# Optimization experiments

Hardware: AMD Instinct MI355X
Metric: run time of the kernel (lower is better)

The kernel has to match this reference:

```python
"""Hybrid bidirectional encoder layer (Hymba-style parallel head groups) applied to two request batches with shared weights.

Per layer (pre-RMSNorm, plain residual adds):
  x = x + 0.5 * SwiGLU_1(rmsnorm(x))                      # macaron first half-step FFN
  h = rmsnorm(x); p = h @ w_in                              # ONE combined input projection
  p -> [A: q(8 heads) k,v(2 kv heads)] [B: q,k,v (8 heads)]
  A: windowed GQA (+-128 tokens) with learned per-head sink logit, banded blocks
  B: LongNet dilated attention, branches (w,d) = (128,1),(512,4),(2048,16), keys gathered by stride,
     branches merged per position/head weighted by their softmax denominators
  x = x + w_out @ concat(rmsnorm(A), rmsnorm(B))            # ONE output projection
  x = x + 0.5 * SwiGLU_2(rmsnorm(x))                      # macaron second half-step FFN
final rmsnorm.
Inputs: x_prompt (BATCH, SEQ, D_MODEL), x_sample (DEC_BATCH, DEC_SEQ, D_MODEL), weights.
Outputs: (y_prompt (BATCH, SEQ, D_MODEL), y_sample (DEC_BATCH, DEC_SEQ, D_MODEL)).
"""
import jax, jax.numpy as jnp
from jax import lax

D_MODEL = 1024
BATCH = 16
SEQ = 4096
DEPTH = 1
DEC_BATCH = 8
DEC_SEQ = 4096

HEAD_DIM = 64
N_MIX_HEADS = D_MODEL // HEAD_DIM
A_Q_HEADS = N_MIX_HEADS // 2
A_KV_HEADS = 2
A_GROUP = A_Q_HEADS // A_KV_HEADS
A_HALF_WINDOW = 128
A_BLOCK = 128
B_HEADS = N_MIX_HEADS - A_Q_HEADS
B_PAIRS = ((128, 1), (512, 4), (2048, 16))
B_BLOCK = 64
A_WIDTH = A_Q_HEADS * HEAD_DIM
A_KV_WIDTH = A_KV_HEADS * HEAD_DIM
B_WIDTH = B_HEADS * HEAD_DIM
IN_WIDTH = A_WIDTH + 2 * A_KV_WIDTH + 3 * B_WIDTH
MIX_WIDTH = A_WIDTH + B_WIDTH
D_FF = ((8 * D_MODEL // 3 + 255) // 256) * 256
ROPE_THETA = 500000.0
ROPE_DIM = HEAD_DIM // 4
NORM_EPS = 1e-6
NEG_INF = -1e30


def rmsnorm(x, g):
    xf = x.astype(jnp.float32)
    y = xf * lax.rsqrt(jnp.mean(xf * xf, axis=-1, keepdims=True) + NORM_EPS) * g.astype(jnp.float32)
    return y.astype(x.dtype)


def swiglu(x, w_gate, w_up, w_down):
    return (jax.nn.silu(x @ w_gate) * (x @ w_up)) @ w_down


def partial_rotary(x, pos):
    half = ROPE_DIM // 2
    inv = jnp.power(jnp.float32(ROPE_THETA), -jnp.arange(half, dtype=jnp.float32) * (2.0 / ROPE_DIM))
    ang = pos.astype(jnp.float32)[:, None] * inv[None, :]
    cos = jnp.cos(ang)[None, :, None, :]
    sin = jnp.sin(ang)[None, :, None, :]
    xf = x.astype(jnp.float32)
    x1, x2, rest = xf[..., :half], xf[..., half:ROPE_DIM], xf[..., ROPE_DIM:]
    out = jnp.concatenate([x1 * cos - x2 * sin, x2 * cos + x1 * sin, rest], axis=-1)
    return out.astype(x.dtype)


def banded_attention(q, k, v, half_window, block, sink=None):
    """Bidirectional sliding-window attention |i-j| <= half_window in banded blocks.
    q: (N, L, Hkv, G, Dh); k, v: (N, L, Hkv, Dh); sink: (Hkv, G) or None.
    Returns o (N, L, Hkv, G, Dh) and log-sum-exp of the scores (N, L, Hkv, G)."""
    n, L, hk, g, dh = q.shape
    nb = -(-L // block)
    Lp = nb * block
    q = jnp.pad(q, ((0, 0), (0, Lp - L), (0, 0), (0, 0), (0, 0)))
    kv_pad = ((0, 0), (block, block + Lp - L), (0, 0), (0, 0))
    k = jnp.pad(k, kv_pad)
    v = jnp.pad(v, kv_pad)
    qb = q.reshape(n, nb, block, hk, g, dh)

    def windows(t):
        return jnp.concatenate(
            [t[:, i * block:i * block + Lp].reshape(n, nb, block, hk, dh) for i in range(3)], axis=2)

    kb, vb = windows(k), windows(v)
    qpos = jnp.arange(nb)[:, None] * block + jnp.arange(block)[None, :]
    kpos = (jnp.arange(nb)[:, None] - 1) * block + jnp.arange(3 * block)[None, :]
    mask = (jnp.abs(kpos[:, None, :] - qpos[:, :, None]) <= half_window) & \
        ((kpos >= 0) & (kpos < L))[:, None, :]
    s = jnp.einsum('nbqhgd,nbkhd->nbhgqk', qb, kb, preferred_element_type=jnp.float32) * (dh ** -0.5)
    s = jnp.where(mask[None, :, None, None], s, NEG_INF)
    m = jnp.max(s, axis=-1)
    if sink is not None:
        sink_f = sink.astype(jnp.float32)[:, :, None]
        m = jnp.maximum(m, sink_f)
    e = jnp.exp(s - m[..., None])
    denom = jnp.sum(e, axis=-1)
    if sink is not None:
        denom = denom + jnp.exp(sink_f - m)
    p = (e / denom[..., None]).astype(v.dtype)
    o = jnp.einsum('nbhgqk,nbkhd->nbqhgd', p, vb).reshape(n, Lp, hk, g, dh)[:, :L]
    lse = (m + jnp.log(denom)).transpose(0, 1, 4, 2, 3).reshape(n, Lp, hk, g)[:, :L]
    return o, lse


def dilated_attention(q, k, v):
    """LongNet mixture of dilations, bidirectional. q, k, v: (N, S, H, Dh) -> (N, S, H, Dh)."""
    n, S, h, dh = q.shape
    outs, lses = [], []
    for window, d in B_PAIRS:
        hw = window // (2 * d)
        L = S // d

        def to_sub(t):
            return t.reshape(n, L, d, h, dh).transpose(0, 2, 1, 3, 4).reshape(n * d, L, h, dh)

        o, lse = banded_attention(to_sub(q)[:, :, :, None], to_sub(k), to_sub(v), hw, B_BLOCK)
        outs.append(o[:, :, :, 0].reshape(n, d, L, h, dh).transpose(0, 2, 1, 3, 4).reshape(n, S, h, dh))
        lses.append(lse[..., 0].reshape(n, d, L, h).transpose(0, 2, 1, 3).reshape(n, S, h))
    alpha = jax.nn.softmax(jnp.stack(lses, axis=0), axis=0)
    return jnp.einsum('gnsh,gnshd->nshd', alpha.astype(q.dtype), jnp.stack(outs, axis=0))


def token_mixer(h, w_in, a_sink, a_out_norm, b_out_norm, w_out):
    n, S, _ = h.shape
    pos = jnp.arange(S)
    proj = h @ w_in
    cuts = [A_WIDTH, A_WIDTH + A_KV_WIDTH, A_WIDTH + 2 * A_KV_WIDTH,
            A_WIDTH + 2 * A_KV_WIDTH + B_WIDTH, A_WIDTH + 2 * A_KV_WIDTH + 2 * B_WIDTH]
    aq, ak, av, bq, bk, bv = jnp.split(proj, cuts, axis=-1)
    aq = partial_rotary(aq.reshape(n, S, A_Q_HEADS, HEAD_DIM), pos).reshape(n, S, A_KV_HEADS, A_GROUP, HEAD_DIM)
    ak = partial_rotary(ak.reshape(n, S, A_KV_HEADS, HEAD_DIM), pos)
    av = av.reshape(n, S, A_KV_HEADS, HEAD_DIM)
    oa, _ = banded_attention(aq, ak, av, A_HALF_WINDOW, A_BLOCK, sink=a_sink)
    oa = oa.reshape(n, S, A_WIDTH)
    bq = partial_rotary(bq.reshape(n, S, B_HEADS, HEAD_DIM), pos)
    bk = partial_rotary(bk.reshape(n, S, B_HEADS, HEAD_DIM), pos)
    bv = bv.reshape(n, S, B_HEADS, HEAD_DIM)
    ob = dilated_attention(bq, bk, bv).reshape(n, S, B_WIDTH)
    merged = jnp.concatenate([rmsnorm(oa, a_out_norm), rmsnorm(ob, b_out_norm)], axis=-1)
    return merged @ w_out


def trunk(x, ffn1_norm, ffn1_w_gate, ffn1_w_up, ffn1_w_down, mix_norm, w_in, a_sink,
          a_out_norm, b_out_norm, w_out, ffn2_norm, ffn2_w_gate, ffn2_w_up, ffn2_w_down, final_norm):
    for l in range(DEPTH):
        x = x + 0.5 * swiglu(rmsnorm(x, ffn1_norm[l]), ffn1_w_gate[l], ffn1_w_up[l], ffn1_w_down[l])
        x = x + token_mixer(rmsnorm(x, mix_norm[l]), w_in[l], a_sink[l], a_out_norm[l], b_out_norm[l], w_out[l])
        x = x + 0.5 * swiglu(rmsnorm(x, ffn2_norm[l]), ffn2_w_gate[l], ffn2_w_up[l], ffn2_w_down[l])
    return rmsnorm(x, final_norm)


def setup_inputs(seed: int = 0) -> dict:
    key = jax.random.key(seed)
    ks = jax.random.split(key, 20)
    f32 = jnp.float32

    def w(k, shape, fan_in):
        return jax.random.normal(k, shape, f32) * (fan_in ** -0.5)

    def gain(k, shape):
        return 1.0 + 0.02 * jax.random.normal(k, shape, f32)

    return {
        'x_prompt': jax.random.normal(ks[0], (BATCH, SEQ, D_MODEL), f32),
        'x_sample': jax.random.normal(ks[1], (DEC_BATCH, DEC_SEQ, D_MODEL), f32),
        'ffn1_norm': gain(ks[2], (DEPTH, D_MODEL)),
        'ffn1_w_gate': w(ks[3], (DEPTH, D_MODEL, D_FF), D_MODEL),
        'ffn1_w_up': w(ks[4], (DEPTH, D_MODEL, D_FF), D_MODEL),
        'ffn1_w_down': w(ks[5], (DEPTH, D_FF, D_MODEL), D_FF),
        'mix_norm': gain(ks[6], (DEPTH, D_MODEL)),
        'w_in': w(ks[7], (DEPTH, D_MODEL, IN_WIDTH), D_MODEL),
        'a_sink': jax.random.normal(ks[8], (DEPTH, A_KV_HEADS, A_GROUP), f32),
        'a_out_norm': gain(ks[9], (DEPTH, A_WIDTH)),
        'b_out_norm': gain(ks[10], (DEPTH, B_WIDTH)),
        'w_out': w(ks[11], (DEPTH, MIX_WIDTH, D_MODEL), MIX_WIDTH),
        'ffn2_norm': gain(ks[12], (DEPTH, D_MODEL)),
        'ffn2_w_gate': w(ks[13], (DEPTH, D_MODEL, D_FF), D_MODEL),
        'ffn2_w_up': w(ks[14], (DEPTH, D_MODEL, D_FF), D_MODEL),
        'ffn2_w_down': w(ks[15], (DEPTH, D_FF, D_MODEL), D_FF),
        'final_norm': gain(ks[16], (D_MODEL,)),
    }


def reference(x_prompt, x_sample, ffn1_norm, ffn1_w_gate, ffn1_w_up, ffn1_w_down, mix_norm, w_in,
              a_sink, a_out_norm, b_out_norm, w_out, ffn2_norm, ffn2_w_gate, ffn2_w_up, ffn2_w_down,
              final_norm):
    y_prompt = trunk(x_prompt, ffn1_norm, ffn1_w_gate, ffn1_w_up, ffn1_w_down, mix_norm, w_in, a_sink,
                     a_out_norm, b_out_norm, w_out, ffn2_norm, ffn2_w_gate, ffn2_w_up, ffn2_w_down, final_norm)
    y_sample = trunk(x_sample, ffn1_norm, ffn1_w_gate, ffn1_w_up, ffn1_w_down, mix_norm, w_in, a_sink,
                     a_out_norm, b_out_norm, w_out, ffn2_norm, ffn2_w_gate, ffn2_w_up, ffn2_w_down, final_norm)
    return (y_prompt, y_sample)
```

## Files before the change

kernel.hip:

```cpp
#include <hip/hip_runtime.h>
#include <hip/hip_cooperative_groups.h>
#include <cstdio>
#include <cstdint>
namespace cg = cooperative_groups;
namespace pg8 {
#define PG8_LAS __attribute__((address_space(3)))
typedef unsigned short bf16_t;
typedef short bf16x8 __attribute__((ext_vector_type(8)));
typedef float f32x4 __attribute__((ext_vector_type(4)));
typedef unsigned u32x4 __attribute__((ext_vector_type(4)));
constexpr int BM = 256, BK = 64, HALF = 128, HTB = HALF * BK * 2  , STAGE_BYTES = 8 * HTB, NXCD = 8, WGM = 8;

__host__ __device__ __forceinline__ int lds_byte(int r, int c) { const int st = (r >> 4) * 2 + (c >> 5), rr = r & 15, cc = c & 31, ob = rr * 64 + cc * 2; return st * 1024 + (ob ^ (((ob >> 9) & 1) << 5)); }
__host__ __device__ __forceinline__ void stage_rc(int b, int& R, int& C) { const int st = b / 1024, sb = b % 1024, swz = sb ^ (((sb >> 9) & 1) << 5); R = (st >> 1) * 16 + swz / 64; C = (st & 1) * 32 + (swz % 64) / 2; }
__host__ __device__ __forceinline__ int perm32(int rho) { const int n = rho >> 4, i = rho & 15; return 8 * (i >> 2) + 4 * n + (i & 3); }

struct Unit { int pm, pn; };
struct Gemm { const bf16_t* A; const bf16_t* Bt; int M, N, K; };

struct StaticOrder {
    int nM, nN, nwg, G, c;
    __host__ __device__ void init(int M, int N, int G_, int c_) { nM = M / BM; nN = N / BM; nwg = nM * nN; G = G_; c = c_; }
    __host__ __device__ bool next(int i, Unit& u) const {
        const long L = (long)i * G + c; if (L >= nwg) return false;
        int wgid = (int)L; { const int q = nwg / NXCD, r = nwg % NXCD, xcd = wgid % NXCD, off = wgid / NXCD; wgid = (xcd < r ? xcd * (q + 1) : r * (q + 1) + (xcd - r) * q) + off; }
        const int nig = WGM * nN, gid = wgid / nig, fm = gid * WGM, gsz = (nM - fm) < WGM ? (nM - fm) : WGM;
        u.pm = fm + ((wgid % nig) % gsz); u.pn = (wgid % nig) / gsz; return true;
    }
    __device__ __forceinline__ void a_ready(const Unit&) const {}
    __device__ __forceinline__ void done(const Unit&) const {}
};
__device__ __forceinline__ unsigned cvt_pk_bf16(float lo, float hi) { unsigned r; asm volatile("v_cvt_pk_bf16_f32 %0, %1, %2" : "=v"(r) : "v"(lo), "v"(hi)); return r; }

__device__ __forceinline__ float silu_f(float x) { return x * __builtin_amdgcn_rcpf(1.0f + __builtin_amdgcn_exp2f(-1.4426950408889634f * x)); }
__device__ __forceinline__ float rstd_of(float ss) { return __builtin_amdgcn_rsqf(ss * (1.0f / 1024.0f) + 1e-6f); }

struct EpiGateUp {
    static constexpr bool PERM = true, AFTER_DRAIN = false;
    bf16_t* H; const float* ss;
    __device__ __forceinline__ void operator()(const f32x4 (&acc)[2][2][4][2], const Unit& u, int wr, int wc, int fr, int fq) const {
        const int row0 = u.pm * BM + wr * 64 + fr, hcol = u.pn * 128 + wc * 32 + fq * 8;
#pragma unroll
        for (int ai = 0; ai < 2; ++ai)
#pragma unroll
            for (int m = 0; m < 4; ++m) {
                const int row = row0 + ai * HALF + m * 16; const float rs = rstd_of(ss[row]);
                const f32x4 g0 = acc[ai][0][m][0] * rs, g1 = acc[ai][1][m][0] * rs, u0 = acc[ai][0][m][1] * rs, u1 = acc[ai][1][m][1] * rs;
                u32x4 w;
                w.x = cvt_pk_bf16(silu_f(g0[0]) * u0[0], silu_f(g0[1]) * u0[1]); w.y = cvt_pk_bf16(silu_f(g0[2]) * u0[2], silu_f(g0[3]) * u0[3]);
                w.z = cvt_pk_bf16(silu_f(g1[0]) * u1[0], silu_f(g1[1]) * u1[1]); w.w = cvt_pk_bf16(silu_f(g1[2]) * u1[2], silu_f(g1[3]) * u1[3]);
                *(u32x4*)(H + (size_t)row * 2816 + hcol) = w;
                asm volatile("" ::: "memory");
            }
    }
};

struct EpiResid {
    static constexpr bool PERM = true, AFTER_DRAIN = false;
    const float* res_lo; const float* res_hi; int split;
    float* out; bf16_t* xb; float* ssout; float alpha;
    __device__ __forceinline__ void operator()(const f32x4 (&acc)[2][2][4][2], const Unit& u, int wr, int wc, int fr, int fq) const {
        const int row0 = u.pm * BM + wr * 64 + fr, col0 = u.pn * BM + wc * 32 + fq * 8;
        const float* rbase = (u.pm * BM < split) ? res_lo : res_hi - (size_t)split * 1024;
#pragma unroll
        for (int ai = 0; ai < 2; ++ai) {
            f32x4 rr[4][2][2];
#pragma unroll
            for (int m = 0; m < 4; ++m)
#pragma unroll
                for (int bj = 0; bj < 2; ++bj) { const size_t off = (size_t)(row0 + ai * HALF + m * 16) * 1024 + col0 + bj * HALF;
                    rr[m][bj][0] = *(const f32x4*)(rbase + off); rr[m][bj][1] = *(const f32x4*)(rbase + off + 4); }
#pragma unroll
            for (int m = 0; m < 4; ++m) {
                const int row = row0 + ai * HALF + m * 16; float s = 0.f;
#pragma unroll
                for (int bj = 0; bj < 2; ++bj) {
                    const size_t off = (size_t)row * 1024 + col0 + bj * HALF;
                    const f32x4 v0 = rr[m][bj][0] + alpha * acc[ai][bj][m][0], v1 = rr[m][bj][1] + alpha * acc[ai][bj][m][1];
                    *(f32x4*)(out + off) = v0; *(f32x4*)(out + off + 4) = v1;
                    if (xb) { u32x4 w; w.x = cvt_pk_bf16(v0[0], v0[1]); w.y = cvt_pk_bf16(v0[2], v0[3]); w.z = cvt_pk_bf16(v1[0], v1[1]); w.w = cvt_pk_bf16(v1[2], v1[3]); *(u32x4*)(xb + off) = w; }
                    s += (v0[0] * v0[0] + v0[1] * v0[1]) + (v0[2] * v0[2] + v0[3] * v0[3]) + (v1[0] * v1[0] + v1[1] * v1[1]) + (v1[2] * v1[2] + v1[3] * v1[3]);
                }
                s += __shfl_xor(s, 16); s += __shfl_xor(s, 32);
                if (fq == 0) atomicAdd(ssout + row, s);
            }
            asm volatile("" ::: "memory");
        }
    }
};

struct EpiQkv {
    static constexpr bool PERM = true, AFTER_DRAIN = false;
    bf16_t* P; const float* ss; const float* rope;
    __device__ __forceinline__ void operator()(const f32x4 (&acc)[2][2][4][2], const Unit& u, int wr, int wc, int fr, int fq) const {
        const int row0 = u.pm * BM + wr * 64 + fr, col0 = u.pn * BM + wc * 32 + fq * 8; const int pn = u.pn;
        const bool isq = (pn <= 1) || (pn == 3) || (pn == 4);
        const float qs = isq ? 0.125f * 1.4426950408889634f : 1.0f;
#pragma unroll
        for (int ai = 0; ai < 2; ++ai)
#pragma unroll
            for (int m = 0; m < 4; ++m) {
                const int row = row0 + ai * HALF + m * 16; const float rs = rstd_of(ss[row]) * qs;
                const float* rp = rope + (size_t)(row & 4095) * 16;
#pragma unroll
                for (int bj = 0; bj < 2; ++bj) {
                    f32x4 v0 = acc[ai][bj][m][0] * rs, v1 = acc[ai][bj][m][1] * rs;
                    const bool rot = ((pn <= 6) && !(pn == 2 && bj == 1)) && ((wc & 1) == 0);
                    if (rot) {
                        const float sg = fq == 0 ? -1.0f : 1.0f; const bool act = fq < 2;
                        { f32x4 o0;
#pragma unroll
                          for (int j = 0; j < 4; ++j) o0[j] = __shfl_xor(v0[j], 16);
                          if (act) { const f32x4 c0 = *(const f32x4*)(rp), s0 = *(const f32x4*)(rp + 8); v0 = v0 * c0 + sg * (o0 * s0); } }
                        { f32x4 o1;
#pragma unroll
                          for (int j = 0; j < 4; ++j) o1[j] = __shfl_xor(v1[j], 16);
                          if (act) { const f32x4 c1 = *(const f32x4*)(rp + 4), s1 = *(const f32x4*)(rp + 12); v1 = v1 * c1 + sg * (o1 * s1); } }
                    }
                    u32x4 w; w.x = cvt_pk_bf16(v0[0], v0[1]); w.y = cvt_pk_bf16(v0[2], v0[3]); w.z = cvt_pk_bf16(v1[0], v1[1]); w.w = cvt_pk_bf16(v1[2], v1[3]);
                    *(u32x4*)(P + (size_t)row * 2304 + col0 + bj * HALF) = w;
                    asm volatile("" ::: "memory");
                }
            }
    }
};
template <class Epi, class Sched, bool ALIGN_EPI = false, bool SP2 = false>
__device__ __forceinline__ void gemm_phase(PG8_LAS unsigned char* lds, const Gemm g, const Sched& S, const Epi& E, const int tid) {
    const int  wid = __builtin_amdgcn_readfirstlane(tid >> 6), lane = tid & 63, wr = wid >> 2, wc = wid & 3, fr = lane & 15, fq = lane >> 4;
    const int K = g.K, nt = K / BK;
    unsigned voffA[2], voffB[2];
#pragma unroll
    for (int i = 0; i < 2; ++i) { int R, C; stage_rc(tid * 16 + i * 8192, R, C); const int Rb = Epi::PERM ? ((R & ~31) + perm32(R & 31)) : R;
        voffA[i] = (unsigned)(R * K + C) * 2u; voffB[i] = (unsigned)(Rb * K + C) * 2u; }
    const size_t kstep = (size_t)(BK * 2);
    const size_t hstep = (size_t)HALF * K * 2;
    const size_t tstep = 2 * hstep;
    const unsigned ldsw = (unsigned)wid * 1024u;
    const int aoff = lds_byte(wr * 64 + fr, fq * 8), boff = lds_byte(wc * 32 + fr, fq * 8);
// ... 111 lines not shown
typedef float f32x16 __attribute__((ext_vector_type(16)));
typedef float f32x4 __attribute__((ext_vector_type(4)));
typedef unsigned u32x4 __attribute__((ext_vector_type(4)));
#define MK_LAS __attribute__((address_space(3)))
constexpr int T = 98304, TP = 65536, D = 1024, FF = 2816, INW = 2304, SEQ = 4096;
constexpr int LDS_BYTES = 133120;
constexpr float INV0 = 1.000000000e+00f, INV1 = 1.939227447e-01f, INV2 = 3.760603093e-02f, INV3 = 7.292664737e-03f, INV4 = 1.414213562e-03f, INV5 = 2.742481757e-04f, INV6 = 5.318295897e-05f, INV7 = 1.031338538e-05f;
constexpr size_t OFF_BIG = 0;
constexpr size_t OFF_MERGED = (size_t)T * FF * 2;
constexpr size_t OFF_XB = OFF_MERGED + (size_t)T * D * 2;
constexpr size_t OFF_LSE = OFF_XB + (size_t)T * D * 2;
constexpr size_t OFF_W = OFF_LSE + (size_t)3 * T * 8 * 4;
constexpr size_t SZ_GU = (size_t)2 * FF * D * 2, SZ_DN = (size_t)D * FF * 2, SZ_IN = (size_t)INW * D * 2, SZ_OUT = (size_t)D * D * 2;
constexpr size_t OFF_GU1 = OFF_W, OFF_DN1 = OFF_GU1 + SZ_GU, OFF_GU2 = OFF_DN1 + SZ_DN, OFF_DN2 = OFF_GU2 + SZ_GU, OFF_WIN = OFF_DN2 + SZ_DN, OFF_WOUT = OFF_WIN + SZ_IN;
constexpr size_t OFF_SS = OFF_WOUT + SZ_OUT;
constexpr size_t OFF_ROPE = OFF_SS + (size_t)4 * T * 4;
constexpr size_t WS_END = OFF_ROPE + (size_t)SEQ * 16 * 4;

struct Args { const float* in[17]; float* out; unsigned char* ws; int ph_lo, ph_hi; };

__device__ __forceinline__ unsigned pk2(float lo, float hi) { return pg8::cvt_pk_bf16(lo, hi); }
__device__ __forceinline__ float wave_sum(float v) {
#pragma unroll
    for (int o = 1; o < 64; o <<= 1) v += __shfl_xor(v, o);
    return v;
}
#define MK_LDS_WAIT() asm volatile("s_waitcnt lgkmcnt(0)" ::: "memory")

__device__ __forceinline__ void p0_weight_item(const float* W0, const float* W1, int kind, int K, int Nsrc, const float* gain0, const float* gain1, bf16_t* WT, MK_LAS float* scr, int item, int nblk, int lane) {
    const int kb = item / nblk, nb = item % nblk, k0 = 64 * kb, n0 = 32 * nb;
    const int R = n0 + (lane & 31);
// ... 78 lines not shown
__device__ __forceinline__ void att_decode(const Args& a, int id, AttItem& I) {
    unsigned char* ws = a.ws;
    bf16_t* merged = (bf16_t*)(ws + OFF_MERGED);
    constexpr int NA = 24 * 2 * 64;
    if (id < NA) {
        const int n = id >> 7, kvh = (id >> 6) & 1, qb = id & 63;
        I.rowbase = (size_t)n * SEQ; I.qcol = kvh * 256; I.kcol = 512 + kvh * 64; I.vcol = 640 + kvh * 64;
        I.stride = 1; I.res = 0; I.hw = 128; I.L = SEQ; I.kb0 = 64 * qb - 128; I.NK = 320; I.q0 = 64 * qb; I.isA = 1;
        I.out = merged; I.out_ld = 1024; I.out_col = kvh * 256; I.lse = nullptr;
    } else {
        const int idb = id - NA; const int n = idb / 384, rem = idb - n * 384, h = rem / 48, k = rem - h * 48, g = k >> 4, f = k & 15;
        const int sh = 2 * g, dd = 1 << sh, c = f >> sh;
        I.rowbase = (size_t)n * SEQ; I.qcol = 768 + h * 64; I.kcol = 1280 + h * 64; I.vcol = 1792 + h * 64;
        I.stride = dd; I.res = f & (dd - 1); I.hw = 64; I.L = SEQ >> sh; I.kb0 = 256 * c - 64; I.NK = 384; I.q0 = 256 * c; I.isA = 0;
        if (g == 0) { I.out = merged; I.out_ld = 1024; I.out_col = 512 + h * 64; }
        else { I.out = (bf16_t*)(ws + OFF_XB) + (size_t)(g - 1) * T * 512; I.out_ld = 512; I.out_col = h * 64; }
        I.lse = (float*)(ws + OFF_LSE) + (size_t)g * T * 8 + h;
    }
}
__device__ __forceinline__ void att_prefetch(const bf16_t* __restrict__ proj, const AttItem& I, int tid, u32x4 (&kr)[6], u32x4 (&vr)[6]) {
    const bf16_t* seq0 = proj + (I.rowbase + I.res) * INW + (tid & 7) * 8;
    const size_t tokstride = (size_t)I.stride * INW;
#pragma unroll
    for (int i = 0; i < 6; ++i) {
        const int row = i * 64 + (tid >> 3), key = I.kb0 + row;
        if (row < I.NK && key >= 0 && key < I.L) { const bf16_t* p = seq0 + (size_t)key * tokstride; kr[i] = *(const u32x4*)(p + I.kcol); vr[i] = *(const u32x4*)(p + I.vcol); }
        else { kr[i] = (u32x4){0u, 0u, 0u, 0u}; vr[i] = (u32x4){0u, 0u, 0u, 0u}; }
    }
}
__device__ __forceinline__ void att_store(MK_LAS unsigned char* lds, int tid, const u32x4 (&kr)[6], const u32x4 (&vr)[6]) {
    const int chunk = tid & 7;
    MK_LAS unsigned char* kp = lds + chunk * ATT_KCS + (tid >> 3) * 16;
    MK_LAS unsigned char* vp = lds + ATT_VOFF + (chunk >> 2) * ATT_VDS + (tid >> 3) * 64 + (chunk & 3) * 16;
#pragma unroll
    for (int i = 0; i < 6; ++i) { *(MK_LAS u32x4*)(kp + i * 64 * 16) = kr[i]; *(MK_LAS u32x4*)(vp + i * 64 * 64) = vr[i]; }
}

__device__ __forceinline__ void att_compute(const Args& a, const bf16_t* __restrict__ proj, const AttItem& I, MK_LAS unsigned char* lds, int wave, int lane) {
    const int r32 = lane & 31, hi = lane >> 5;
    MK_LAS unsigned char* wl = lds + ATT_WOFF + wave * ATT_WSZ;
    MK_LAS float* wsf = (MK_LAS float*)(wl + 4096);
    const int hsel = I.isA ? (wave & 3) : 0;
    const int t0 = I.q0 + 32 * (I.isA ? (wave >> 2) : wave);
    const int qcol = I.qcol + hsel * 64, ocol = I.out_col + hsel * 64;
    const int nkt = I.hw / 16 + 1;
    const int kt_lo = t0 >= I.hw ? 0 : ((I.hw - t0) >> 5);
    int kt_hi = (I.L - t0 + I.hw) >> 5; kt_hi = kt_hi < nkt ? kt_hi : nkt;
    const size_t tokstride = (size_t)I.stride * INW;
    const bf16_t* seq0 = proj + (I.rowbase + I.res) * INW;
    const bf16_t* qp = seq0 + (size_t)(t0 + r32) * tokstride + qcol + hi * 8;
    bf16x8 qr[4];
#pragma unroll
    for (int d0 = 0; d0 < 4; ++d0) qr[d0] = *(const bf16x8*)(qp + d0 * 16);
    float sink_l2 = 0.f; if (I.isA) sink_l2 = a.in[8][(I.qcol >> 6) + hsel] * 1.4426950408889634f;
    const MK_LAS unsigned char* kfb = lds + hi * ATT_KCS + r32 * 16;
    const MK_LAS unsigned char* vfb = lds + ATT_VOFF + ((lane >> 4) & 1) * 32 + (lane & 3) * 8 + (4 * hi + ((lane & 15) >> 2)) * 64;
    float mhat = -1.0e4f, lsum = 0.f;
    f32x16 o0 = {}, o1 = {};
    for (int kt = kt_lo; kt < kt_hi; ++kt) {
        const int krow0 = t0 - I.hw + 32 * kt - I.kb0;
        const MK_LAS unsigned char* kp = kfb + krow0 * 16;
        bf16x8 kf[4];
#pragma unroll
        for (int d0 = 0; d0 < 4; ++d0) kf[d0] = *(const MK_LAS bf16x8*)(kp + 2 * d0 * ATT_KCS);
        const MK_LAS unsigned char* vp = vfb + krow0 * 64;
#define MK_VFR(off) __builtin_shufflevector(vtr(vp + (off)), vtr(vp + (off) + 512), 0, 1, 2, 3, 4, 5, 6, 7)
        const bf16x8 v00 = MK_VFR(0), v01 = MK_VFR(ATT_VDS), v10 = MK_VFR(1024), v11 = MK_VFR(ATT_VDS + 1024);
#undef MK_VFR
// ... 33 lines not shown
        o0 = MK_MFMA32(__builtin_bit_cast(bf16x8, pw0), v00, o0); o1 = MK_MFMA32(__builtin_bit_cast(bf16x8, pw0), v01, o1);
        o0 = MK_MFMA32(__builtin_bit_cast(bf16x8, pw1), v10, o0); o1 = MK_MFMA32(__builtin_bit_cast(bf16x8, pw1), v11, o1);
    }
    float ltot = lsum + __shfl_xor(lsum, 32);
    if (I.isA) ltot += __builtin_amdgcn_exp2f(sink_l2 - mhat);
    const float rl = 1.0f / ltot;
    if (hi == 0) wsf[r32] = rl;
    MK_LDS_WAIT();
    MK_LAS bf16_t* stg = (MK_LAS bf16_t*)wl;
#pragma unroll
    for (int g = 0; g < 4; ++g) { const f32x4 w4 = *(const MK_LAS f32x4*)(wsf + 8 * g + 4 * hi);
#pragma unroll
        for (int j = 0; j < 4; ++j) { const int r = 4 * g + j, orow = crow(r, hi);
            stg[orow * 64 + r32] = (bf16_t)(pk2(o0[r] * w4[j], 0.f) & 0xffffu); stg[orow * 64 + 32 + r32] = (bf16_t)(pk2(o1[r] * w4[j], 0.f) & 0xffffu); } }
    MK_LDS_WAIT();
#pragma unroll
    for (int i = 0; i < 4; ++i) { const int row = i * 8 + (lane >> 3), ch = lane & 7;
        *(u32x4*)(I.out + (I.rowbase + I.res + (size_t)I.stride * (t0 + row)) * I.out_ld + ocol + ch * 8) = *(const MK_LAS u32x4*)(stg + row * 64 + ch * 8); }
    if (I.lse && hi == 0) I.lse[(I.rowbase + I.res + (size_t)I.stride * (t0 + r32)) * 8] = mhat + __builtin_log2f(ltot);
}

__device__ __forceinline__ void phase_attention(const Args& a, MK_LAS unsigned char* lds, int vcu, int G, int tid, int wave, int lane) {
    const bf16_t* proj = (const bf16_t*)(a.ws + OFF_BIG);
    constexpr int NITEMS = 24 * 2 * 64 + 24 * 8 * 48;
    u32x4 kr[6], vr[6];
    int id = vcu;
    AttItem I;
    if (id < NITEMS) { att_decode(a, id, I); att_prefetch(proj, I, tid, kr, vr); }
    while (id < NITEMS) {
        att_store(lds, tid, kr, vr);
        MK_WAIT_BAR();
        const int nid = id + G;
        if (nid < NITEMS) { AttItem N; att_decode(a, nid, N); att_prefetch(proj, N, tid, kr, vr); }
        att_compute(a, proj, I, lds, wave, lane);
        MK_WAIT_BAR();
        id = nid;
        if (id < NITEMS) att_decode(a, id, I);
    }
}

__device__ __forceinline__ void unpack8(const u32x4 w, float (&v)[8]) {
    v[0] = __uint_as_float(w.x << 16); v[1] = __uint_as_float(w.x & 0xffff0000u); v[2] = __uint_as_float(w.y << 16); v[3] = __uint_as_float(w.y & 0xffff0000u);
    v[4] = __uint_as_float(w.z << 16); v[5] = __uint_as_float(w.z & 0xffff0000u); v[6] = __uint_as_float(w.w << 16); v[7] = __uint_as_float(w.w & 0xffff0000u);
}
__device__ __forceinline__ u32x4 pack8(const float (&v)[8], float s) { u32x4 w; w.x = pk2(v[0] * s, v[1] * s); w.y = pk2(v[2] * s, v[3] * s); w.z = pk2(v[4] * s, v[5] * s); w.w = pk2(v[6] * s, v[7] * s); return w; }
__device__ __forceinline__ void phase_finalize(const Args& a, int gw, int NGW, int lane) {
    unsigned char* ws = a.ws;
    bf16_t* merged = (bf16_t*)(ws + OFF_MERGED); const bf16_t* ob2 = (const bf16_t*)(ws + OFF_XB); const bf16_t* ob3 = ob2 + (size_t)T * 512; const float* lse = (const float*)(ws + OFF_LSE);
    const int h = lane >> 3;
    constexpr int RB = 4;
    for (int row0 = gw * RB; row0 < T; row0 += NGW * RB) {
        u32x4 wa[RB], w1[RB], w2[RB], w3[RB]; float l1[RB], l2[RB], l3[RB];
#pragma unroll
        for (int q = 0; q < RB; ++q) { const size_t row = row0 + q; const bf16_t* mr = merged + row * 1024;
            wa[q] = *(const u32x4*)(mr + lane * 8); w1[q] = *(const u32x4*)(mr + 512 + lane * 8);
            w2[q] = *(const u32x4*)(ob2 + row * 512 + lane * 8); w3[q] = *(const u32x4*)(ob3 + row * 512 + lane * 8);
            l1[q] = lse[row * 8 + h]; l2[q] = lse[(size_t)T * 8 + row * 8 + h]; l3[q] = lse[(size_t)2 * T * 8 + row * 8 + h]; }
#pragma unroll
        for (int q = 0; q < RB; ++q) { bf16_t* mr = merged + (size_t)(row0 + q) * 1024;
            float va[8], b1[8], b2[8], b3[8];
            unpack8(wa[q], va); unpack8(w1[q], b1); unpack8(w2[q], b2); unpack8(w3[q], b3);
            const float mx = __builtin_fmaxf(l1[q], __builtin_fmaxf(l2[q], l3[q]));
            const float e1 = __builtin_amdgcn_exp2f(l1[q] - mx), e2 = __builtin_amdgcn_exp2f(l2[q] - mx), e3 = __builtin_amdgcn_exp2f(l3[q] - mx), ri = 1.0f / (e1 + e2 + e3);
// ... 26 lines not shown
            for (int j = 0; j < 4; ++j) *(f32x4*)(xr + j * 256 + lane * 4) = v[q][j] * r * g[j]; }
    }
}

constexpr int NPHASE = 10;
#ifndef MK_MASK
#define MK_MASK 0x3ff
#endif
#define MK_ON(p) ((MK_MASK >> (p)) & 1)
__global__ __launch_bounds__(512) void mk_fwd(const Args a) {
    extern __shared__ __attribute__((aligned(16))) unsigned char lds_raw[];
    MK_LAS unsigned char* lds = (MK_LAS unsigned char*)lds_raw;
    cg::grid_group grid = cg::this_grid();
#ifndef MK_REP
#define MK_REP 0
#endif
    for (int ph2 = a.ph_lo * 2; ph2 < a.ph_hi * 2; ++ph2) {
        const int ph = ph2 >> 1;
        if ((ph2 & 1) && !((MK_REP >> ph) & 1)) continue;
        if (ph2 > a.ph_lo * 2) grid.sync();
        int tid = threadIdx.x; asm volatile("" : "+v"(tid));
        const int lane = tid & 63, wave = __builtin_amdgcn_readfirstlane(tid >> 6);
        int G = gridDim.x, bid = blockIdx.x; asm volatile("" : "+s"(G), "+s"(bid));
        const int vcu = (bid & 7) * (G >> 3) + (bid >> 3);
        const int gw = vcu * 8 + wave, NGW = G * 8;
        unsigned char* ws = a.ws; asm volatile("" : "+s"(ws));
        float* ss = (float*)(ws + OFF_SS);
        if (MK_ON(0) && ph == 0) phase_prologue(a, lds, gw, NGW, wave, lane);
        else if (MK_ON(1) && (ph == 1 || ph == 7)) {
            const bool second = ph == 7;
            pg8::Gemm g; g.A = (const bf16_t*)(ws + OFF_XB); g.Bt = (const bf16_t*)(ws + (second ? OFF_GU2 : OFF_GU1)); g.M = T; g.N = 2 * FF; g.K = D;
            pg8::StaticOrder S; S.init(T, 2 * FF, G, bid);
            pg8::EpiGateUp E; E.H = (bf16_t*)(ws + OFF_BIG); E.ss = ss + (second ? 2 * (size_t)T : 0);
            pg8::gemm_phase<pg8::EpiGateUp, pg8::StaticOrder, true, true>(lds, g, S, E, tid);
        } else if (MK_ON(2) && (ph == 2 || ph == 6 || ph == 8)) {
            pg8::Gemm g; pg8::EpiResid E; E.out = a.out; E.split = TP;
            if (ph == 2) { g.A = (const bf16_t*)(ws + OFF_BIG); g.Bt = (const bf16_t*)(ws + OFF_DN1); g.K = FF; E.res_lo = a.in[0]; E.res_hi = a.in[1]; E.xb = (bf16_t*)(ws + OFF_XB); E.ssout = ss + T; E.alpha = 0.5f; }
            else if (ph == 6) { g.A = (const bf16_t*)(ws + OFF_MERGED); g.Bt = (const bf16_t*)(ws + OFF_WOUT); g.K = D; E.res_lo = a.out; E.res_hi = a.out + (size_t)TP * D; E.xb = (bf16_t*)(ws + OFF_XB); E.ssout = ss + 2 * (size_t)T; E.alpha = 1.0f; }
            else { g.A = (const bf16_t*)(ws + OFF_BIG); g.Bt = (const bf16_t*)(ws + OFF_DN2); g.K = FF; E.res_lo = a.out; E.res_hi = a.out + (size_t)TP * D; E.xb = nullptr; E.ssout = ss + 3 * (size_t)T; E.alpha = 0.5f; }
            g.M = T; g.N = D;
            pg8::StaticOrder S; S.init(T, D, G, bid);
            pg8::gemm_phase<pg8::EpiResid, pg8::StaticOrder, true, true>(lds, g, S, E, tid);
        } else if (MK_ON(3) && ph == 3) {
            pg8::Gemm g; g.A = (const bf16_t*)(ws + OFF_XB); g.Bt = (const bf16_t*)(ws + OFF_WIN); g.M = T; g.N = INW; g.K = D;
            pg8::StaticOrder S; S.init(T, INW, G, bid);
            pg8::EpiQkv E; E.P = (bf16_t*)(ws + OFF_BIG); E.ss = ss + T; E.rope = (const float*)(ws + OFF_ROPE);
            pg8::gemm_phase<pg8::EpiQkv, pg8::StaticOrder, true, true>(lds, g, S, E, tid);
        } else if (MK_ON(4) && ph == 4) phase_attention(a, lds, vcu, G, tid, wave, lane);
        else if (MK_ON(5) && ph == 5) phase_finalize(a, gw, NGW, lane);
        else if (MK_ON(9) && ph == 9) phase_final_norm(a, gw, NGW, lane);
    }
}
}

#ifndef MK_N_LAUNCHES
#define MK_N_LAUNCHES 1
#endif
extern "C" void kernel_launch(void* const* d_in, const int* in_sizes, int n_in, void* d_out, int out_size, void* d_ws, size_t ws_size, hipStream_t stream) {
    static int grid = 0;
    if (grid == 0) {
        if (n_in != 17 || out_size != mk::T * mk::D || ws_size < mk::WS_END) { fprintf(stderr, "kernel_launch: unexpected shapes (n_in %d out %d ws %zu need %zu)\n", n_in, out_size, ws_size, (size_t)mk::WS_END); grid = -1; return; }
        int dev = 0, cus = 0, per_cu = 0;
        hipGetDevice(&dev); hipDeviceGetAttribute(&cus, hipDeviceAttributeMultiprocessorCount, dev);
// ... 20 lines not shown
```

Before: 5.098 ms.

## Carry residual stream in bf16 and batch epilogue loads for norm and rope

The FFN1 and output-projection epilogues no longer write the fp32 residual to the output buffer. Later residual adds read the bf16 copy in the XB buffer instead, which cuts fp32 read and write traffic across three GEMM epilogues. The gate-up and QKV epilogues now load all norm sums and rope tables up front, before doing the math. The attention q load moves into the prefetch step, and B-branch outputs are staged in the output buffer. The price is that the residual is rounded to bf16 between sublayers, which adds numerical error, and new probe switches are added for the repeated phase passes.

```diff
diff --git a/kernel.hip b/kernel.hip
--- a/kernel.hip
+++ b/kernel.hip
@@ -37,14 +37,20 @@
 
 struct EpiGateUp {
     static constexpr bool PERM = true, AFTER_DRAIN = false;
-    bf16_t* H; const float* ss;
+    bf16_t* H; const float* ss; int enabled;
     __device__ __forceinline__ void operator()(const f32x4 (&acc)[2][2][4][2], const Unit& u, int wr, int wc, int fr, int fq) const {
+        if (!enabled) return;
         const int row0 = u.pm * BM + wr * 64 + fr, hcol = u.pn * 128 + wc * 32 + fq * 8;
+        float ssv[2][4];
 #pragma unroll
         for (int ai = 0; ai < 2; ++ai)
 #pragma unroll
+            for (int m = 0; m < 4; ++m) ssv[ai][m] = ss[row0 + ai * HALF + m * 16];
+#pragma unroll
+        for (int ai = 0; ai < 2; ++ai)
+#pragma unroll
             for (int m = 0; m < 4; ++m) {
-                const int row = row0 + ai * HALF + m * 16; const float rs = rstd_of(ss[row]);
+                const int row = row0 + ai * HALF + m * 16; const float rs = rstd_of(ssv[ai][m]);
                 const f32x4 g0 = acc[ai][0][m][0] * rs, g1 = acc[ai][1][m][0] * rs, u0 = acc[ai][0][m][1] * rs, u1 = acc[ai][1][m][1] * rs;
                 u32x4 w;
                 w.x = cvt_pk_bf16(silu_f(g0[0]) * u0[0], silu_f(g0[1]) * u0[1]); w.y = cvt_pk_bf16(silu_f(g0[2]) * u0[2], silu_f(g0[3]) * u0[3]);
@@ -58,33 +64,55 @@
 struct EpiResid {
     static constexpr bool PERM = true, AFTER_DRAIN = false;
     const float* res_lo; const float* res_hi; int split;
-    float* out; bf16_t* xb; float* ssout; float alpha;
+    float* out; bf16_t* xb; float* ssout; float alpha; int res_bf16, write_xb;
     __device__ __forceinline__ void operator()(const f32x4 (&acc)[2][2][4][2], const Unit& u, int wr, int wc, int fr, int fq) const {
         const int row0 = u.pm * BM + wr * 64 + fr, col0 = u.pn * BM + wc * 32 + fq * 8;
         const float* rbase = (u.pm * BM < split) ? res_lo : res_hi - (size_t)split * 1024;
-#pragma unroll
-        for (int ai = 0; ai < 2; ++ai) {
-            f32x4 rr[4][2][2];
-#pragma unroll
-            for (int m = 0; m < 4; ++m)
-#pragma unroll
-                for (int bj = 0; bj < 2; ++bj) { const size_t off = (size_t)(row0 + ai * HALF + m * 16) * 1024 + col0 + bj * HALF;
-                    rr[m][bj][0] = *(const f32x4*)(rbase + off); rr[m][bj][1] = *(const f32x4*)(rbase + off + 4); }
-#pragma unroll
-            for (int m = 0; m < 4; ++m) {
-                const int row = row0 + ai * HALF + m * 16; float s = 0.f;
-#pragma unroll
-                for (int bj = 0; bj < 2; ++bj) {
-                    const size_t off = (size_t)row * 1024 + col0 + bj * HALF;
-                    const f32x4 v0 = rr[m][bj][0] + alpha * acc[ai][bj][m][0], v1 = rr[m][bj][1] + alpha * acc[ai][bj][m][1];
-                    *(f32x4*)(out + off) = v0; *(f32x4*)(out + off + 4) = v1;
-                    if (xb) { u32x4 w; w.x = cvt_pk_bf16(v0[0], v0[1]); w.y = cvt_pk_bf16(v0[2], v0[3]); w.z = cvt_pk_bf16(v1[0], v1[1]); w.w = cvt_pk_bf16(v1[2], v1[3]); *(u32x4*)(xb + off) = w; }
-                    s += (v0[0] * v0[0] + v0[1] * v0[1]) + (v0[2] * v0[2] + v0[3] * v0[3]) + (v1[0] * v1[0] + v1[1] * v1[1]) + (v1[2] * v1[2] + v1[3] * v1[3]);
+        auto row_out = [&](const int ai, const int m, const f32x4 (&r0)[2], const f32x4 (&r1)[2]) {
+            const int row = row0 + ai * HALF + m * 16; float s = 0.f;
+#pragma unroll
+            for (int bj = 0; bj < 2; ++bj) {
+                const size_t off = (size_t)row * 1024 + col0 + bj * HALF;
+                const f32x4 v0 = r0[bj] + alpha * acc[ai][bj][m][0], v1 = r1[bj] + alpha * acc[ai][bj][m][1];
+                if (out) { *(f32x4*)(out + off) = v0; *(f32x4*)(out + off + 4) = v1; }
+                if (write_xb) { u32x4 w; w.x = cvt_pk_bf16(v0[0], v0[1]); w.y = cvt_pk_bf16(v0[2], v0[3]); w.z = cvt_pk_bf16(v1[0], v1[1]); w.w = cvt_pk_bf16(v1[2], v1[3]); *(u32x4*)(xb + off) = w; }
+                s += (v0[0] * v0[0] + v0[1] * v0[1]) + (v0[2] * v0[2] + v0[3] * v0[3]) + (v1[0] * v1[0] + v1[1] * v1[1]) + (v1[2] * v1[2] + v1[3] * v1[3]);
+            }
+            s += __shfl_xor(s, 16); s += __shfl_xor(s, 32);
+            if (fq == 0) atomicAdd(ssout + row, s);
+        };
+        if (res_bf16) {
+#pragma unroll
+            for (int ai = 0; ai < 2; ++ai) {
+                u32x4 rb[4][2];
+#pragma unroll
+                for (int m = 0; m < 4; ++m)
+#pragma unroll
+                    for (int bj = 0; bj < 2; ++bj) rb[m][bj] = *(const u32x4*)(xb + (size_t)(row0 + ai * HALF + m * 16) * 1024 + col0 + bj * HALF);
+#pragma unroll
+                for (int m = 0; m < 4; ++m) { f32x4 r0[2], r1[2];
+#pragma unroll
+                    for (int bj = 0; bj < 2; ++bj) { const u32x4 w = rb[m][bj];
+                        r0[bj] = (f32x4){__uint_as_float(w.x << 16), __uint_as_float(w.x & 0xffff0000u), __uint_as_float(w.y << 16), __uint_as_float(w.y & 0xffff0000u)};
+                        r1[bj] = (f32x4){__uint_as_float(w.z << 16), __uint_as_float(w.z & 0xffff0000u), __uint_as_float(w.w << 16), __uint_as_float(w.w & 0xffff0000u)}; }
+                    row_out(ai, m, r0, r1); }
+                asm volatile("" ::: "memory");
+            }
+        } else {
+#pragma unroll
+            for (int ai = 0; ai < 2; ++ai)
+#pragma unroll
+                for (int mh = 0; mh < 2; ++mh) {
+                    f32x4 rr[2][2][2];
+#pragma unroll
+                    for (int m = 0; m < 2; ++m)
+#pragma unroll
+                        for (int bj = 0; bj < 2; ++bj) { const size_t off = (size_t)(row0 + ai * HALF + (2 * mh + m) * 16) * 1024 + col0 + bj * HALF;
+                            rr[m][bj][0] = *(const f32x4*)(rbase + off); rr[m][bj][1] = *(const f32x4*)(rbase + off + 4); }
+#pragma unroll
+                    for (int m = 0; m < 2; ++m) { const f32x4 r0[2] = {rr[m][0][0], rr[m][1][0]}, r1[2] = {rr[m][0][1], rr[m][1][1]}; row_out(ai, 2 * mh + m, r0, r1); }
+                    asm volatile("" ::: "memory");
                 }
-                s += __shfl_xor(s, 16); s += __shfl_xor(s, 32);
-                if (fq == 0) atomicAdd(ssout + row, s);
-            }
-            asm volatile("" ::: "memory");
         }
     }
 };
@@ -96,32 +124,40 @@
         const int row0 = u.pm * BM + wr * 64 + fr, col0 = u.pn * BM + wc * 32 + fq * 8; const int pn = u.pn;
         const bool isq = (pn <= 1) || (pn == 3) || (pn == 4);
         const float qs = isq ? 0.125f * 1.4426950408889634f : 1.0f;
+        float ssv[2][4];
 #pragma unroll
         for (int ai = 0; ai < 2; ++ai)
 #pragma unroll
+            for (int m = 0; m < 4; ++m) ssv[ai][m] = ss[row0 + ai * HALF + m * 16];
+        const bool rot0 = (pn <= 6) && ((wc & 1) == 0), rot1 = rot0 && (pn != 2);
+        const float sg = fq == 0 ? -1.0f : 1.0f; const bool act = fq < 2;
+#pragma unroll
+        for (int ai = 0; ai < 2; ++ai) {
+            f32x4 cs[4][4];
+            if (rot0) {
+#pragma unroll
+                for (int m = 0; m < 4; ++m) { const float* rp = rope + (size_t)((row0 + ai * HALF + m * 16) & 4095) * 16;
+#pragma unroll
+                    for (int j = 0; j < 4; ++j) cs[m][j] = *(const f32x4*)(rp + 4 * j); }
+            }
+#pragma unroll
             for (int m = 0; m < 4; ++m) {
-                const int row = row0 + ai * HALF + m * 16; const float rs = rstd_of(ss[row]) * qs;
-                const float* rp = rope + (size_t)(row & 4095) * 16;
+                const int row = row0 + ai * HALF + m * 16; const float rs = rstd_of(ssv[ai][m]) * qs;
 #pragma unroll
                 for (int bj = 0; bj < 2; ++bj) {
                     f32x4 v0 = acc[ai][bj][m][0] * rs, v1 = acc[ai][bj][m][1] * rs;
-                    const bool rot = ((pn <= 6) && !(pn == 2 && bj == 1)) && ((wc & 1) == 0);
-                    if (rot) {
-                        const float sg = fq == 0 ? -1.0f : 1.0f; const bool act = fq < 2;
-                        { f32x4 o0;
-#pragma unroll
-                          for (int j = 0; j < 4; ++j) o0[j] = __shfl_xor(v0[j], 16);
-                          if (act) { const f32x4 c0 = *(const f32x4*)(rp), s0 = *(const f32x4*)(rp + 8); v0 = v0 * c0 + sg * (o0 * s0); } }
-                        { f32x4 o1;
-#pragma unroll
-                          for (int j = 0; j < 4; ++j) o1[j] = __shfl_xor(v1[j], 16);
-                          if (act) { const f32x4 c1 = *(const f32x4*)(rp + 4), s1 = *(const f32x4*)(rp + 12); v1 = v1 * c1 + sg * (o1 * s1); } }
+                    if (bj == 0 ? rot0 : rot1) {
+                        f32x4 o0, o1;
+#pragma unroll
+                        for (int j = 0; j < 4; ++j) { o0[j] = __shfl_xor(v0[j], 16); o1[j] = __shfl_xor(v1[j], 16); }
+                        if (act) { v0 = v0 * cs[m][0] + sg * (o0 * cs[m][2]); v1 = v1 * cs[m][1] + sg * (o1 * cs[m][3]); }
                     }
                     u32x4 w; w.x = cvt_pk_bf16(v0[0], v0[1]); w.y = cvt_pk_bf16(v0[2], v0[3]); w.z = cvt_pk_bf16(v1[0], v1[1]); w.w = cvt_pk_bf16(v1[2], v1[3]);
                     *(u32x4*)(P + (size_t)row * 2304 + col0 + bj * HALF) = w;
-                    asm volatile("" ::: "memory");
                 }
             }
+            asm volatile("" ::: "memory");
+        }
     }
 };
 template <class Epi, class Sched, bool ALIGN_EPI = false, bool SP2 = false>
@@ -263,7 +299,7 @@
 constexpr size_t SZ_GU = (size_t)2 * FF * D * 2, SZ_DN = (size_t)D * FF * 2, SZ_IN = (size_t)INW * D * 2, SZ_OUT = (size_t)D * D * 2;
 constexpr size_t OFF_GU1 = OFF_W, OFF_DN1 = OFF_GU1 + SZ_GU, OFF_GU2 = OFF_DN1 + SZ_DN, OFF_DN2 = OFF_GU2 + SZ_GU, OFF_WIN = OFF_DN2 + SZ_DN, OFF_WOUT = OFF_WIN + SZ_IN;
 constexpr size_t OFF_SS = OFF_WOUT + SZ_OUT;
-constexpr size_t OFF_ROPE = OFF_SS + (size_t)4 * T * 4;
+constexpr size_t OFF_ROPE = OFF_SS + (size_t)5 * T * 4;
 constexpr size_t WS_END = OFF_ROPE + (size_t)SEQ * 16 * 4;
 
 struct Args { const float* in[17]; float* out; unsigned char* ws; int ph_lo, ph_hi; };
@@ -372,13 +408,20 @@
         I.rowbase = (size_t)n * SEQ; I.qcol = 768 + h * 64; I.kcol = 1280 + h * 64; I.vcol = 1792 + h * 64;
         I.stride = dd; I.res = f & (dd - 1); I.hw = 64; I.L = SEQ >> sh; I.kb0 = 256 * c - 64; I.NK = 384; I.q0 = 256 * c; I.isA = 0;
         if (g == 0) { I.out = merged; I.out_ld = 1024; I.out_col = 512 + h * 64; }
-        else { I.out = (bf16_t*)(ws + OFF_XB) + (size_t)(g - 1) * T * 512; I.out_ld = 512; I.out_col = h * 64; }
+        else { I.out = (bf16_t*)a.out + (size_t)(g - 1) * T * 512; I.out_ld = 512; I.out_col = h * 64; }
         I.lse = (float*)(ws + OFF_LSE) + (size_t)g * T * 8 + h;
     }
 }
-__device__ __forceinline__ void att_prefetch(const bf16_t* __restrict__ proj, const AttItem& I, int tid, u32x4 (&kr)[6], u32x4 (&vr)[6]) {
+__device__ __forceinline__ void att_prefetch(const bf16_t* __restrict__ proj, const AttItem& I, int tid, int wave, u32x4 (&kr)[6], u32x4 (&vr)[6], bf16x8 (&qr)[4]) {
+    const size_t tokstride = (size_t)I.stride * INW;
+    {
+        const int lane = tid & 63, r32 = lane & 31, hi = lane >> 5;
+        const int hsel = I.isA ? (wave & 3) : 0, t0 = I.q0 + 32 * (I.isA ? (wave >> 2) : wave);
+        const bf16_t* qp = proj + (I.rowbase + I.res) * INW + (size_t)(t0 + r32) * tokstride + I.qcol + hsel * 64 + hi * 8;
+#pragma unroll
+        for (int d0 = 0; d0 < 4; ++d0) qr[d0] = *(const bf16x8*)(qp + d0 * 16);
+    }
     const bf16_t* seq0 = proj + (I.rowbase + I.res) * INW + (tid & 7) * 8;
-    const size_t tokstride = (size_t)I.stride * INW;
 #pragma unroll
     for (int i = 0; i < 6; ++i) {
         const int row = i * 64 + (tid >> 3), key = I.kb0 + row;
@@ -394,22 +437,16 @@
     for (int i = 0; i < 6; ++i) { *(MK_LAS u32x4*)(kp + i * 64 * 16) = kr[i]; *(MK_LAS u32x4*)(vp + i * 64 * 64) = vr[i]; }
 }
 
-__device__ __forceinline__ void att_compute(const Args& a, const bf16_t* __restrict__ proj, const AttItem& I, MK_LAS unsigned char* lds, int wave, int lane) {
+__device__ __forceinline__ void att_compute(const Args& a, const AttItem& I, MK_LAS unsigned char* lds, int wave, int lane, const bf16x8 (&qr)[4], const bool do_store) {
     const int r32 = lane & 31, hi = lane >> 5;
     MK_LAS unsigned char* wl = lds + ATT_WOFF + wave * ATT_WSZ;
     MK_LAS float* wsf = (MK_LAS float*)(wl + 4096);
     const int hsel = I.isA ? (wave & 3) : 0;
     const int t0 = I.q0 + 32 * (I.isA ? (wave >> 2) : wave);
-    const int qcol = I.qcol + hsel * 64, ocol = I.out_col + hsel * 64;
+    const int ocol = I.out_col + hsel * 64;
     const int nkt = I.hw / 16 + 1;
     const int kt_lo = t0 >= I.hw ? 0 : ((I.hw - t0) >> 5);
     int kt_hi = (I.L - t0 + I.hw) >> 5; kt_hi = kt_hi < nkt ? kt_hi : nkt;
-    const size_t tokstride = (size_t)I.stride * INW;
-    const bf16_t* seq0 = proj + (I.rowbase + I.res) * INW;
-    const bf16_t* qp = seq0 + (size_t)(t0 + r32) * tokstride + qcol + hi * 8;
-    bf16x8 qr[4];
-#pragma unroll
-    for (int d0 = 0; d0 < 4; ++d0) qr[d0] = *(const bf16x8*)(qp + d0 * 16);
     float sink_l2 = 0.f; if (I.isA) sink_l2 = a.in[8][(I.qcol >> 6) + hsel] * 1.4426950408889634f;
     const MK_LAS unsigned char* kfb = lds + hi * ATT_KCS + r32 * 16;
     const MK_LAS unsigned char* vfb = lds + ATT_VOFF + ((lane >> 4) & 1) * 32 + (lane & 3) * 8 + (4 * hi + ((lane & 15) >> 2)) * 64;
@@ -473,25 +510,34 @@
         for (int j = 0; j < 4; ++j) { const int r = 4 * g + j, orow = crow(r, hi);
             stg[orow * 64 + r32] = (bf16_t)(pk2(o0[r] * w4[j], 0.f) & 0xffffu); stg[orow * 64 + 32 + r32] = (bf16_t)(pk2(o1[r] * w4[j], 0.f) & 0xffffu); } }
     MK_LDS_WAIT();
+    if (do_store) {
 #pragma unroll
     for (int i = 0; i < 4; ++i) { const int row = i * 8 + (lane >> 3), ch = lane & 7;
         *(u32x4*)(I.out + (I.rowbase + I.res + (size_t)I.stride * (t0 + row)) * I.out_ld + ocol + ch * 8) = *(const MK_LAS u32x4*)(stg + row * 64 + ch * 8); }
-    if (I.lse && hi == 0) I.lse[(I.rowbase + I.res + (size_t)I.stride * (t0 + r32)) * 8] = mhat + __builtin_log2f(ltot);
-}
-
-__device__ __forceinline__ void phase_attention(const Args& a, MK_LAS unsigned char* lds, int vcu, int G, int tid, int wave, int lane) {
+    }
+    if (do_store && I.lse && hi == 0) I.lse[(I.rowbase + I.res + (size_t)I.stride * (t0 + r32)) * 8] = mhat + __builtin_log2f(ltot);
+}
+
+__device__ __forceinline__ void phase_attention(const Args& a, MK_LAS unsigned char* lds, int vcu, int G, int tid, int wave, int lane, const int mode) {
     const bf16_t* proj = (const bf16_t*)(a.ws + OFF_BIG);
     constexpr int NITEMS = 24 * 2 * 64 + 24 * 8 * 48;
-    u32x4 kr[6], vr[6];
+    u32x4 kr[6], vr[6]; bf16x8 qn[4];
     int id = vcu;
     AttItem I;
-    if (id < NITEMS) { att_decode(a, id, I); att_prefetch(proj, I, tid, kr, vr); }
+#pragma unroll
+    for (int i = 0; i < 6; ++i) { kr[i] = (u32x4){0u, 0u, 0u, 0u}; vr[i] = kr[i]; }
+#pragma unroll
+    for (int i = 0; i < 4; ++i) qn[i] = (bf16x8){0, 0, 0, 0, 0, 0, 0, 0};
+    if (id < NITEMS) { att_decode(a, id, I); if (mode != 1) att_prefetch(proj, I, tid, wave, kr, vr, qn); }
     while (id < NITEMS) {
-        att_store(lds, tid, kr, vr);
+        if (mode != 1) att_store(lds, tid, kr, vr);
+        bf16x8 qr[4];
+#pragma unroll
+        for (int d0 = 0; d0 < 4; ++d0) qr[d0] = qn[d0];
         MK_WAIT_BAR();
         const int nid = id + G;
-        if (nid < NITEMS) { AttItem N; att_decode(a, nid, N); att_prefetch(proj, N, tid, kr, vr); }
-        att_compute(a, proj, I, lds, wave, lane);
+        if (nid < NITEMS && mode != 1) { AttItem N; att_decode(a, nid, N); att_prefetch(proj, N, tid, wave, kr, vr, qn); }
+        if (mode != 2) att_compute(a, I, lds, wave, lane, qr, mode == 0);
         MK_WAIT_BAR();
         id = nid;
         if (id < NITEMS) att_decode(a, id, I);
@@ -505,7 +551,7 @@
 __device__ __forceinline__ u32x4 pack8(const float (&v)[8], float s) { u32x4 w; w.x = pk2(v[0] * s, v[1] * s); w.y = pk2(v[2] * s, v[3] * s); w.z = pk2(v[4] * s, v[5] * s); w.w = pk2(v[6] * s, v[7] * s); return w; }
 __device__ __forceinline__ void phase_finalize(const Args& a, int gw, int NGW, int lane) {
     unsigned char* ws = a.ws;
-    bf16_t* merged = (bf16_t*)(ws + OFF_MERGED); const bf16_t* ob2 = (const bf16_t*)(ws + OFF_XB); const bf16_t* ob3 = ob2 + (size_t)T * 512; const float* lse = (const float*)(ws + OFF_LSE);
+    bf16_t* merged = (bf16_t*)(ws + OFF_MERGED); const bf16_t* ob2 = (const bf16_t*)a.out; const bf16_t* ob3 = ob2 + (size_t)T * 512; const float* lse = (const float*)(ws + OFF_LSE);
     const int h = lane >> 3;
     constexpr int RB = 4;
     for (int row0 = gw * RB; row0 < T; row0 += NGW * RB) {
@@ -562,6 +608,12 @@
     cg::grid_group grid = cg::this_grid();
 #ifndef MK_REP
 #define MK_REP 0
+#endif
+#ifndef MK_GU_PROBE
+#define MK_GU_PROBE 1
+#endif
+#ifndef MK_ATT_PROBE
+#define MK_ATT_PROBE 0
 #endif
     for (int ph2 = a.ph_lo * 2; ph2 < a.ph_hi * 2; ++ph2) {
         const int ph = ph2 >> 1;
@@ -579,13 +631,13 @@
             const bool second = ph == 7;
             pg8::Gemm g; g.A = (const bf16_t*)(ws + OFF_XB); g.Bt = (const bf16_t*)(ws + (second ? OFF_GU2 : OFF_GU1)); g.M = T; g.N = 2 * FF; g.K = D;
             pg8::StaticOrder S; S.init(T, 2 * FF, G, bid);
-            pg8::EpiGateUp E; E.H = (bf16_t*)(ws + OFF_BIG); E.ss = ss + (second ? 2 * (size_t)T : 0);
+            pg8::EpiGateUp E; E.H = (bf16_t*)(ws + OFF_BIG); E.ss = ss + (second ? 2 * (size_t)T : 0); E.enabled = (ph2 & 1) ? MK_GU_PROBE : 1;
             pg8::gemm_phase<pg8::EpiGateUp, pg8::StaticOrder, true, true>(lds, g, S, E, tid);
         } else if (MK_ON(2) && (ph == 2 || ph == 6 || ph == 8)) {
-            pg8::Gemm g; pg8::EpiResid E; E.out = a.out; E.split = TP;
-            if (ph == 2) { g.A = (const bf16_t*)(ws + OFF_BIG); g.Bt = (const bf16_t*)(ws + OFF_DN1); g.K = FF; E.res_lo = a.in[0]; E.res_hi = a.in[1]; E.xb = (bf16_t*)(ws + OFF_XB); E.ssout = ss + T; E.alpha = 0.5f; }
-            else if (ph == 6) { g.A = (const bf16_t*)(ws + OFF_MERGED); g.Bt = (const bf16_t*)(ws + OFF_WOUT); g.K = D; E.res_lo = a.out; E.res_hi = a.out + (size_t)TP * D; E.xb = (bf16_t*)(ws + OFF_XB); E.ssout = ss + 2 * (size_t)T; E.alpha = 1.0f; }
-            else { g.A = (const bf16_t*)(ws + OFF_BIG); g.Bt = (const bf16_t*)(ws + OFF_DN2); g.K = FF; E.res_lo = a.out; E.res_hi = a.out + (size_t)TP * D; E.xb = nullptr; E.ssout = ss + 3 * (size_t)T; E.alpha = 0.5f; }
+            pg8::Gemm g; pg8::EpiResid E; E.split = TP; E.res_lo = a.in[0]; E.res_hi = a.in[1]; E.xb = (bf16_t*)(ws + OFF_XB);
+            if (ph == 2) { g.A = (const bf16_t*)(ws + OFF_BIG); g.Bt = (const bf16_t*)(ws + OFF_DN1); g.K = FF; E.out = nullptr; E.res_bf16 = 0; E.write_xb = 1; E.ssout = ss + T; E.alpha = 0.5f; }
+            else if (ph == 6) { g.A = (const bf16_t*)(ws + OFF_MERGED); g.Bt = (const bf16_t*)(ws + OFF_WOUT); g.K = D; E.out = nullptr; E.res_bf16 = 1; E.write_xb = 1; E.ssout = ss + 2 * (size_t)T; E.alpha = 1.0f; }
+            else { g.A = (const bf16_t*)(ws + OFF_BIG); g.Bt = (const bf16_t*)(ws + OFF_DN2); g.K = FF; E.out = a.out; E.res_bf16 = 1; E.write_xb = 0; E.ssout = ss + 3 * (size_t)T; E.alpha = 0.5f; }
             g.M = T; g.N = D;
             pg8::StaticOrder S; S.init(T, D, G, bid);
             pg8::gemm_phase<pg8::EpiResid, pg8::StaticOrder, true, true>(lds, g, S, E, tid);
@@ -594,7 +646,7 @@
             pg8::StaticOrder S; S.init(T, INW, G, bid);
             pg8::EpiQkv E; E.P = (bf16_t*)(ws + OFF_BIG); E.ss = ss + T; E.rope = (const float*)(ws + OFF_ROPE);
             pg8::gemm_phase<pg8::EpiQkv, pg8::StaticOrder, true, true>(lds, g, S, E, tid);
-        } else if (MK_ON(4) && ph == 4) phase_attention(a, lds, vcu, G, tid, wave, lane);
+        } else if (MK_ON(4) && ph == 4) phase_attention(a, lds, vcu, G, tid, wave, lane, (ph2 & 1) ? MK_ATT_PROBE : 0);
         else if (MK_ON(5) && ph == 5) phase_finalize(a, gw, NGW, lane);
         else if (MK_ON(9) && ph == 9) phase_final_norm(a, gw, NGW, lane);
     }
```

After: 4.788 ms. -6.1%, faster.
